# Optimization experiments

Hardware: AMD Instinct MI355X
Metric: run time of the kernel (lower is better)

The kernel has to match this reference:

```python
import math
import jax
import jax.numpy as jnp
from jax import lax
import numpy as np

D_MODEL = 1024
BATCH = 16
SEQ = 2048
DEPTH = 2

GRID_W = 64
CTX_LEN = 256
N_MOD = 9
FFN_HIDDEN = 2816
NORM_EPS = 1e-6
ROPE_THETA = 10000.0
Q_BLOCK = 128

DIFF_HEADS = 4
DIFF_HD = 64
MLA_HEADS = 4
MLA_Q_RANK = 256
MLA_KV_RANK = 128
MLA_NOPE = 128
MLA_ROPE = 64
MLA_V = 128
MLA_SCALE = (MLA_NOPE + MLA_ROPE) ** -0.5

SSD_HEADS = 16
SSD_HD = 64
SSD_INNER = SSD_HEADS * SSD_HD
SSD_GROUPS = 4
SSD_STATE = 128
SSD_CONV = 5
SSD_CHUNK = 128

NA_HEADS = 8
NA_HD = 64
NA_WIN_R = 8
NA_WIN_C = 16

DIFF_W = DIFF_HEADS * 2 * DIFF_HD
MLA_OUT = MLA_HEADS * MLA_V
AB_SIZES = (DIFF_W, DIFF_W, DIFF_W, MLA_Q_RANK, MLA_KV_RANK, MLA_ROPE)
IN_AB = DIFF_W * 3 + MLA_Q_RANK + MLA_KV_RANK + MLA_ROPE
MIX_AB = DIFF_W + MLA_OUT
SSD_CONV_CH = SSD_INNER + 2 * SSD_GROUPS * SSD_STATE
NA_W = NA_HEADS * NA_HD
CD_SIZES = (SSD_INNER, SSD_CONV_CH, 2 * SSD_HEADS, NA_W, NA_W, NA_W)
IN_CD = SSD_INNER + SSD_CONV_CH + 2 * SSD_HEADS + 3 * NA_W
MIX_CD = SSD_INNER + NA_W


def _split(p, sizes):
    return jnp.split(p, [int(s) for s in np.cumsum(sizes)[:-1]], axis=-1)


def rms_norm(x, g):
    xf = x.astype(jnp.float32)
    y = xf * lax.rsqrt(jnp.mean(xf * xf, axis=-1, keepdims=True) + NORM_EPS)
    return (y * g.astype(jnp.float32)).astype(x.dtype)


def ada_norm(x, g, shift, scale):
    return rms_norm(x, g) * (1.0 + scale) + shift


def swiglu(h, w_in, w_out):
    gate, up = jnp.split(h @ w_in, 2, axis=-1)
    return (jax.nn.silu(gate) * up) @ w_out


def axial_rope_table(n_tok, dim, dtype):
    t = jnp.arange(n_tok)
    row = (t // GRID_W).astype(jnp.float32)
    col = (t % GRID_W).astype(jnp.float32)
    nf = dim // 4
    freqs = ROPE_THETA ** (-jnp.arange(nf, dtype=jnp.float32) / nf)
    ang_r = row[:, None] * freqs
    ang_c = col[:, None] * freqs
    ang = jnp.concatenate([ang_r, ang_r, ang_c, ang_c], axis=-1)
    return jnp.cos(ang).astype(dtype), jnp.sin(ang).astype(dtype)


def apply_rope(x, cos, sin):
    nf = x.shape[-1] // 4
    xs = x.reshape(x.shape[:-1] + (2, 2, nf))
    rot = jnp.stack([-xs[..., 1, :], xs[..., 0, :]], axis=-2).reshape(x.shape)
    bshape = (x.shape[1],) + (1,) * (x.ndim - 3) + (x.shape[-1],)
    return x * cos.reshape(bshape) + rot * sin.reshape(bshape)


def plain_attend(q, k, v, scale):
    s = jnp.einsum('bqhd,bkhd->bhqk', q, k).astype(jnp.float32) * scale
    p = jax.nn.softmax(s, axis=-1).astype(v.dtype)
    return jnp.einsum('bhqk,bkhe->bqhe', p, v)


def diff_attend(q, k, v, lam):
    s = jnp.einsum('bqhcd,bkhcd->bhcqk', q, k).astype(jnp.float32) * (DIFF_HD ** -0.5)
    p = jax.nn.softmax(s, axis=-1)
    a = (p[:, :, 0] - lam * p[:, :, 1]).astype(v.dtype)
    return jnp.einsum('bhqk,bkhe->bqhe', a, v)


def over_query_blocks(attend, q):
    b, s = q.shape[:2]
    qb = q.reshape((b, s // Q_BLOCK, Q_BLOCK) + q.shape[2:]).swapaxes(0, 1)
    ob = lax.map(attend, qb).swapaxes(0, 1)
    return ob.reshape((b, s) + ob.shape[3:])


def mla_heads(c_q, c_kv, k_rope, g_q, w_uq, g_kv, w_ukv, cos, sin):
    lead = c_q.shape[:-1]
    q = (rms_norm(c_q, g_q) @ w_uq).reshape(lead + (MLA_HEADS, MLA_NOPE + MLA_ROPE))
    kv = (rms_norm(c_kv, g_kv) @ w_ukv).reshape(lead + (MLA_HEADS, MLA_NOPE + MLA_V))
    q_nope, q_rope = jnp.split(q, [MLA_NOPE], axis=-1)
    k_nope, v = jnp.split(kv, [MLA_NOPE], axis=-1)
    if cos is not None:
        q_rope = apply_rope(q_rope, cos, sin)
        k_rope = apply_rope(k_rope, cos, sin)
    k_rope = jnp.broadcast_to(k_rope[..., None, :], lead + (MLA_HEADS, MLA_ROPE))
    q = jnp.concatenate([q_nope, q_rope], axis=-1)
    k = jnp.concatenate([k_nope, k_rope], axis=-1)
    return q, k, v


def mixer_ab(hx, hc, w_in, lam_q1, lam_k1, lam_q2, lam_k2, g_sub, g_q, w_uq, g_kv, w_ukv, w_out,
             lambda_init, with_ctx):
    f32 = jnp.float32
    n_lat = hx.shape[1]
    cos_d, sin_d = axial_rope_table(n_lat, DIFF_HD, hx.dtype)
    cos_m, sin_m = axial_rope_table(n_lat, MLA_ROPE, hx.dtype)
    lam = (jnp.exp(jnp.sum(lam_q1.astype(f32) * lam_k1.astype(f32)))
           - jnp.exp(jnp.sum(lam_q2.astype(f32) * lam_k2.astype(f32))) + lambda_init)

    def project(h, cd, sd, cm, sm):
        qd, kd, vd, cq, ckv, kr = _split(h @ w_in, AB_SIZES)
        lead = h.shape[:-1]
        qd = qd.reshape(lead + (DIFF_HEADS, 2, DIFF_HD))
        kd = kd.reshape(lead + (DIFF_HEADS, 2, DIFF_HD))
        vd = vd.reshape(lead + (DIFF_HEADS, 2 * DIFF_HD))
        if cd is not None:
            qd = apply_rope(qd, cd, sd)
            kd = apply_rope(kd, cd, sd)
        qm, km, vm = mla_heads(cq, ckv, kr, g_q, w_uq, g_kv, w_ukv, cm, sm)
        return qd, kd, vd, qm, km, vm

    qd_x, kd_x, vd_x, qm_x, km_x, vm_x = project(hx, cos_d, sin_d, cos_m, sin_m)
    qd_c, kd_c, vd_c, qm_c, km_c, vm_c = project(hc, None, None, None, None)

    def merge(od, om):
        od = rms_norm(od, g_sub) * (1.0 - lambda_init)
        lead = od.shape[:2]
        cat = jnp.concatenate([od.reshape(lead + (DIFF_W,)), om.reshape(lead + (MLA_OUT,))], axis=-1)
        return cat @ w_out

    kd_all = jnp.concatenate([kd_x, kd_c], axis=1)
    vd_all = jnp.concatenate([vd_x, vd_c], axis=1)
    km_all = jnp.concatenate([km_x, km_c], axis=1)
    vm_all = jnp.concatenate([vm_x, vm_c], axis=1)
    od_x = over_query_blocks(lambda qb: diff_attend(qb, kd_all, vd_all, lam), qd_x)
    om_x = over_query_blocks(lambda qb: plain_attend(qb, km_all, vm_all, MLA_SCALE), qm_x)
    out_x = merge(od_x, om_x)
    out_c = None
    if with_ctx:
        out_c = merge(diff_attend(qd_c, kd_c, vd_c, lam), plain_attend(qm_c, km_c, vm_c, MLA_SCALE))
    return out_x, out_c


def dwconv_centred(x, w, b):
    y = lax.conv_general_dilated(
        x, w[:, None, :].astype(x.dtype), window_strides=(1,),
        padding=[(SSD_CONV // 2, SSD_CONV // 2)],
        dimension_numbers=('NWC', 'WIO', 'NWC'), feature_group_count=x.shape[-1])
    return y + b.astype(x.dtype)


def ssd_scan(x, dt, a, bm, cm, d_skip, h0):
    f32 = jnp.float32
    bsz, n, nh, hd = x.shape
    ng, ns = bm.shape[-2:]
    nr = nh // ng
    nc = n // SSD_CHUNK
    cl = SSD_CHUNK
    xf = x.astype(f32)
    xd = (xf * dt[..., None]).reshape(bsz, nc, cl, ng, nr, hd)
    bb = bm.astype(f32).reshape(bsz, nc, cl, ng, ns)
    cc = cm.astype(f32).reshape(bsz, nc, cl, ng, ns)
    a_dt = (dt * a).reshape(bsz, nc, cl, ng, nr).transpose(0, 3, 4, 1, 2)
    a_cs = jnp.cumsum(a_dt, axis=-1)
    tril = jnp.tril(jnp.ones((cl, cl), dtype=bool))
    decay = jnp.exp(jnp.where(tril, a_cs[..., :, None] - a_cs[..., None, :], -jnp.inf))
    cb = jnp.einsum('bclgn,bcsgn->bgcls', cc, bb)
    y_diag = jnp.einsum('bgcls,bgrcls,bcsgrp->bclgrp', cb, decay, xd)
    decay_states = jnp.exp(a_cs[..., -1:] - a_cs)
    states = jnp.einsum('bclgn,bgrcl,bclgrp->bcgrpn', bb, decay_states, xd)
    states = jnp.concatenate([h0.reshape(bsz, 1, ng, nr, hd, ns), states], axis=1)
    tot = jnp.cumsum(jnp.pad(a_cs[..., -1], ((0, 0), (0, 0), (0, 0), (1, 0))), axis=-1)
    tril_c = jnp.tril(jnp.ones((nc + 1, nc + 1), dtype=bool))
    decay_chunk = jnp.exp(jnp.where(tril_c, tot[..., :, None] - tot[..., None, :], -jnp.inf))
    states = jnp.einsum('bgrzc,bcgrpn->bzgrpn', decay_chunk, states)
    y_off = jnp.einsum('bclgn,bcgrpn,bgrcl->bclgrp', cc, states[:, :-1], jnp.exp(a_cs))
    y = (y_diag + y_off).reshape(bsz, n, nh, hd) + d_skip.astype(f32)[:, None] * xf
    return y.astype(x.dtype), states[:, -1].reshape(bsz, nh, hd, ns)


def bidir_ssd(xs, bm, cm, dt, a, d_skip, h0_f, h0_b):
    flip = lambda t: jnp.flip(t, axis=1)
    y_f, h_f = ssd_scan(xs, dt[..., 0, :], a[0], bm, cm, d_skip[0], h0_f)
    y_b, h_b = ssd_scan(flip(xs), flip(dt[..., 1, :]), a[1], flip(bm), flip(cm), d_skip[1], h0_b)
    return y_f + flip(y_b), h_f, h_b


def gated_rms_norm(y, z, g):
    yz = y * jax.nn.silu(z)
    shp = yz.shape[:-1] + (SSD_GROUPS, SSD_INNER // SSD_GROUPS)
    return rms_norm(yz.reshape(shp), g.reshape(SSD_GROUPS, SSD_INNER // SSD_GROUPS)).reshape(yz.shape)


def na_attention(q, k, v, k_ctx, v_ctx, rpb):
    b, s, h, d = q.shape
    rows = s // GRID_W
    kr = min(NA_WIN_R, rows)
    kc = min(NA_WIN_C, GRID_W)
    scale = d ** -0.5
    qcol = jnp.arange(GRID_W)
    key_cols = jnp.clip(qcol - kc // 2, 0, GRID_W - kc)[:, None] + jnp.arange(kc)
    dc = key_cols - qcol[:, None] + (NA_WIN_C - 1)
    k_grid = k.reshape(b, rows, GRID_W, h, d)
    v_grid = v.reshape(b, rows, GRID_W, h, d)
    q_rows = q.reshape(b, rows, GRID_W, h, d).swapaxes(0, 1)
    bias_tab = rpb.astype(jnp.float32)

    def one_row(args):
        r, q_r = args
        r0 = jnp.clip(r - kr // 2, 0, rows - kr)
        dr = r0 + jnp.arange(kr) - r + (NA_WIN_R - 1)
        k_win = lax.dynamic_slice_in_dim(k_grid, r0, kr, axis=1)[:, :, key_cols]
# ... rest of the reference not shown
```

## Files before the change

kernel.hip:

```cpp
#include <hip/hip_runtime.h>
#include <hip/hip_cooperative_groups.h>
#include <cstdio>
#include <cstdint>
namespace cg = cooperative_groups;

#define DI __device__ __forceinline__
#define LAS __attribute__((address_space(3)))
typedef short bf16x8 __attribute__((ext_vector_type(8)));
typedef short s16x4 __attribute__((ext_vector_type(4)));
typedef float f32x2 __attribute__((ext_vector_type(2)));
typedef float f32x4 __attribute__((ext_vector_type(4)));
typedef float f32x16 __attribute__((ext_vector_type(16)));
typedef unsigned u32x2 __attribute__((ext_vector_type(2)));
typedef unsigned u32x4 __attribute__((ext_vector_type(4)));
typedef __bf16 bf16x2_t __attribute__((ext_vector_type(2)));
typedef unsigned short bf16_t;

constexpr int DM = 1024, NB = 16, SEQ = 2048, CTXL = 256, FF = 2816;
constexpr int TX = NB * SEQ;
constexpr int TC = NB * CTXL;
constexpr int TT = TX + TC;
constexpr float EPS = 1e-6f;
constexpr float LOG2E = 1.4426950408889634f;
constexpr int P0W = 2048;
constexpr int QKW = 1792;
constexpr int P1W = 4640;
constexpr int C1_Q = 1024, C1_K = 1536, C1_V = 2048, C1_XBC = 2560, C1_DT = 4608;

constexpr size_t MiB = 1u << 20;
constexpr size_t WS_MOD = 0;
constexpr size_t WS_ROPE = 2 * MiB;
constexpr size_t WS_SSQ = 2 * MiB + 65536;
constexpr size_t WS_W0 = 3 * MiB;
constexpr size_t W_FFN_IN = (size_t)2 * FF * DM * 2;
constexpr size_t W_FFN_OUT = (size_t)DM * FF * 2;
constexpr size_t W0_F1I = WS_W0, W0_F1O = W0_F1I + W_FFN_IN, W0_F2I = W0_F1O + W_FFN_OUT, W0_F2O = W0_F2I + W_FFN_IN;
constexpr size_t W0_ABI = W0_F2O + W_FFN_OUT;
constexpr size_t W0_UP = W0_ABI + (size_t)2048 * 1024 * 2;
constexpr size_t W0_ABO = W0_UP + (size_t)1536 * 1024;
constexpr size_t WS_W1 = 44 * MiB;
constexpr size_t W1_F1I = WS_W1, W1_F1O = W1_F1I + W_FFN_IN, W1_F2I = W1_F1O + W_FFN_OUT, W1_F2O = W1_F2I + W_FFN_IN;
constexpr size_t W1_CDI = W1_F2O + W_FFN_OUT;
constexpr size_t W1_CDO = W1_CDI + (size_t)4864 * 1024 * 2;
constexpr size_t WS_CTXRES = 90 * MiB;
constexpr size_t WS_H = 106 * MiB;
constexpr size_t WS_BIG = 178 * MiB;
constexpr size_t WS_ACT = WS_BIG;
constexpr size_t WS_P0 = WS_BIG;
constexpr size_t WS_QKV = WS_BIG + 144 * MiB;
constexpr size_t WS_ODS = WS_BIG + 270 * MiB;
constexpr size_t WS_P1 = WS_BIG;
constexpr size_t WS_END = WS_BIG + 327 * MiB;

constexpr int LDS_BYTES = 147456;

DI float bf2f(unsigned short b) { return __uint_as_float((unsigned)b << 16); }
DI float bflo(unsigned w) { return __uint_as_float(w << 16); }
DI float bfhi(unsigned w) { return __uint_as_float(w & 0xffff0000u); }
DI unsigned cvtpk(float lo, float hi) { f32x2 v = {lo, hi}; bf16x2_t b = __builtin_convertvector(v, bf16x2_t); return __builtin_bit_cast(unsigned, b); }
DI float ex2(float x) { return __builtin_amdgcn_exp2f(x); }
DI float fexp(float x) { return __builtin_amdgcn_exp2f(x * LOG2E); }
DI float frcp(float x) { return __builtin_amdgcn_rcpf(x); }
DI float siluf(float x) { return x * frcp(1.f + fexp(-x)); }
DI float wave_sum(float v) {
#pragma unroll
    for (int o = 1; o < 64; o <<= 1) v += __shfl_xor(v, o);
    return v;
}
DI int crow(int reg, int h) { return (reg & 3) + 8 * (reg >> 2) + 4 * h; }
#define MFMA32(a, b, c) __builtin_amdgcn_mfma_f32_32x32x16_bf16((a), (b), (c), 0, 0, 0)
typedef short v4i16_t __attribute__((ext_vector_type(4)));
DI s16x4 trread(const LAS unsigned char* p) { return __builtin_bit_cast(s16x4, __builtin_amdgcn_ds_read_tr16_b64_v4i16((LAS v4i16_t*)p)); }
DI bf16x8 cat8(s16x4 lo, s16x4 hi) { return __builtin_shufflevector(lo, hi, 0, 1, 2, 3, 4, 5, 6, 7); }
DI bf16x8 pack8(float a0, float a1, float a2, float a3, float a4, float a5, float a6, float a7) {
    u32x4 p; p.x = cvtpk(a0, a1); p.y = cvtpk(a2, a3); p.z = cvtpk(a4, a5); p.w = cvtpk(a6, a7); return __builtin_bit_cast(bf16x8, p);
}
DI f32x16 zero16() { f32x16 z;
#pragma unroll
    for (int i = 0; i < 16; ++i) z[i] = 0.f;
    return z; }


namespace pg8 {
#define PG8_LAS __attribute__((address_space(3)))

typedef unsigned short bf16_t;
typedef short bf16x8 __attribute__((ext_vector_type(8)));
typedef float f32x4 __attribute__((ext_vector_type(4)));
typedef unsigned u32x4 __attribute__((ext_vector_type(4)));
constexpr int BM = 256, BK = 64, HALF = 128, HTB = HALF * BK * 2  , STAGE_BYTES = 8 * HTB, NXCD = 8, WGM = 8;

__host__ __device__ __forceinline__ int lds_byte(int r, int c) { const int st = (r >> 4) * 2 + (c >> 5), rr = r & 15, cc = c & 31, ob = rr * 64 + cc * 2; return st * 1024 + (ob ^ (((ob >> 9) & 1) << 5)); }
__host__ __device__ __forceinline__ void stage_rc(int b, int& R, int& C) { const int st = b / 1024, sb = b % 1024, swz = sb ^ (((sb >> 9) & 1) << 5); R = (st >> 1) * 16 + swz / 64; C = (st & 1) * 32 + (swz % 64) / 2; }
__host__ __device__ __forceinline__ int perm32(int rho) { const int n = rho >> 4, i = rho & 15; return 8 * (i >> 2) + 4 * n + (i & 3); }

struct Unit { int pm, pn; };
struct Gemm { const bf16_t* A; const bf16_t* Bt; int M, N, K, lda; };

struct StaticOrder {
    int nM, nN, nwg, G, c;
    __host__ __device__ void init(int M, int N, int G_, int c_) { nM = M / BM; nN = N / BM; nwg = nM * nN; G = G_; c = c_; }
    __host__ __device__ bool next(int i, Unit& u) const {
        const long L = (long)i * G + c; if (L >= nwg) return false;
        int wgid = (int)L; { const int q = nwg / NXCD, r = nwg % NXCD, xcd = wgid % NXCD, off = wgid / NXCD; wgid = (xcd < r ? xcd * (q + 1) : r * (q + 1) + (xcd - r) * q) + off; }
        const int nig = WGM * nN, gid = wgid / nig, fm = gid * WGM, gsz = (nM - fm) < WGM ? (nM - fm) : WGM;
        u.pm = fm + ((wgid % nig) % gsz); u.pn = (wgid % nig) / gsz; return true;
    }
    __device__ __forceinline__ void a_ready(const Unit&) const {}
    __device__ __forceinline__ void done(const Unit&) const {}
};


template <class Epi, class Sched, bool ALIGN_EPI = false, bool SP2 = false>
__device__ __forceinline__ void gemm_phase(PG8_LAS unsigned char* lds, const Gemm g, const Sched& S, const Epi& E) {
    int tid_ = threadIdx.x; asm volatile("" : "+v"(tid_));
    const int tid = tid_, wid = __builtin_amdgcn_readfirstlane(tid >> 6), lane = tid & 63, wr = wid >> 2, wc = wid & 3, fr = lane & 15, fq = lane >> 4;
    const int K = g.K, nt = K / BK;
    unsigned voffA[2], voffB[2];
#pragma unroll
    for (int i = 0; i < 2; ++i) { int R, C; stage_rc(tid * 16 + i * 8192, R, C); const int Rb = Epi::PERM ? ((R & ~31) + perm32(R & 31)) : R;
        voffA[i] = (unsigned)(R * g.lda + C) * 2u; voffB[i] = (unsigned)(Rb * K + C) * 2u; }
    const size_t kstep = (size_t)(BK * 2);
    const size_t hstepB = (size_t)HALF * K * 2, hstepA = (size_t)HALF * g.lda * 2;
    const size_t tstepA = 2 * hstepA, tstepB = 2 * hstepB;
    const unsigned ldsw = (unsigned)wid * 1024u;
    const int aoff = lds_byte(wr * 64 + fr, fq * 8), boff = lds_byte(wc * 32 + fr, fq * 8);
#define PG8_SA(b, h) (((b) * 2 + (h)) * HTB)
#define PG8_SB(b, h) ((4 + (b) * 2 + (h)) * HTB)
#define PG8_STAGE(bufoff, gbase, voff) do { _Pragma("unroll") for (int _i = 0; _i < 2; ++_i) \
        __builtin_amdgcn_global_load_lds((const unsigned*)((const char*)(gbase) + (voff)[_i]), (PG8_LAS unsigned*)(lds + (bufoff) + ldsw + _i * 8192), 16, 0, 0); } while (0)
#define PG8_LDA(dst, b, h) do { _Pragma("unroll") for (int m = 0; m < 4; ++m) _Pragma("unroll") for (int k = 0; k < 2; ++k) dst[m][k] = *(const PG8_LAS bf16x8*)(lds + PG8_SA(b, h) + aoff + m * 2048 + k * 1024); } while (0)
#define PG8_LDB(dst, b, h) do { _Pragma("unroll") for (int n = 0; n < 2; ++n) _Pragma("unroll") for (int k = 0; k < 2; ++k) dst[n][k] = *(const PG8_LAS bf16x8*)(lds + PG8_SB(b, h) + boff + n * 2048 + k * 1024); } while (0)
#define PG8_MMA(ai, bj, At, Bt) do { __builtin_amdgcn_s_setprio(1); _Pragma("unroll") for (int m = 0; m < 4; ++m) _Pragma("unroll") for (int n = 0; n < 2; ++n) _Pragma("unroll") for (int k = 0; k < 2; ++k) \
        acc[ai][bj][m][n] = __builtin_amdgcn_mfma_f32_16x16x32_bf16(Bt[n][k], At[m][k], acc[ai][bj][m][n], 0, 0, 0); __builtin_amdgcn_s_setprio(0); } while (0)
#define PG8_WAIT_V(n) asm volatile("s_waitcnt vmcnt(" #n ")" ::: "memory")
#define PG8_WAIT_L(n) asm volatile("s_waitcnt lgkmcnt(" #n ")" ::: "memory")
#define PG8_BAR __builtin_amdgcn_s_barrier()
#define PG8_SCHED __builtin_amdgcn_sched_barrier(0)
    Unit cur, nxt; int ui = 0;
    if (!S.next(0, cur)) return;
    f32x4 acc[2][2][4][2];
#pragma unroll
    for (int a = 0; a < 2; ++a)
#pragma unroll
        for (int b = 0; b < 2; ++b)
#pragma unroll
            for (int m = 0; m < 4; ++m)
#pragma unroll
                for (int n = 0; n < 2; ++n) acc[a][b][m][n] = (f32x4){0.f, 0.f, 0.f, 0.f};
    bf16x8 At[4][2], B0[2][2], B1[2][2];
    const char* cA = (const char*)g.A + (size_t)cur.pm * tstepA; const char* cB = (const char*)g.Bt + (size_t)cur.pn * tstepB;
    S.a_ready(cur);
    if constexpr (SP2) {
        PG8_STAGE(PG8_SB(0, 0), cB, voffB); PG8_STAGE(PG8_SB(0, 1), cB + hstepB, voffB); PG8_STAGE(PG8_SA(0, 0), cA, voffA); PG8_STAGE(PG8_SA(0, 1), cA + hstepA, voffA);
        if (wr == 1) PG8_BAR;
        PG8_WAIT_V(2); PG8_BAR;
        PG8_STAGE(PG8_SB(1, 0), cB + kstep, voffB); PG8_STAGE(PG8_SA(1, 0), cA + kstep, voffA); PG8_STAGE(PG8_SB(1, 1), cB + hstepB + kstep, voffB);
        PG8_WAIT_V(6); PG8_BAR;
    } else {
        PG8_STAGE(PG8_SB(0, 0), cB, voffB); PG8_STAGE(PG8_SA(0, 0), cA, voffA); PG8_STAGE(PG8_SB(0, 1), cB + hstepB, voffB); PG8_STAGE(PG8_SA(0, 1), cA + hstepA, voffA);
        if (wr == 1) PG8_BAR;
        PG8_WAIT_V(4); PG8_BAR;
        PG8_STAGE(PG8_SB(1, 0), cB + kstep, voffB); PG8_STAGE(PG8_SA(1, 0), cA + kstep, voffA); PG8_STAGE(PG8_SB(1, 1), cB + hstepB + kstep, voffB);
        PG8_WAIT_V(6); PG8_BAR;
    }
    for (;;) {
        const bool has_next = S.next(ui + 1, nxt);
        const char* nA = has_next ? (const char*)g.A + (size_t)nxt.pm * tstepA : cA; const char* nB = has_next ? (const char*)g.Bt + (size_t)nxt.pn * tstepB : cB;
        for (int t = 0; t < nt; t += 2) {
            const bool last = (t == nt - 2);
            const char* a1 = cA + (size_t)(t + 1) * kstep;
            const char* a2 = last ? nA : cA + (size_t)(t + 2) * kstep; const char* b2 = last ? nB : cB + (size_t)(t + 2) * kstep;
            const char* a3 = a2 + kstep; const char* b3 = b2 + kstep;
            if (last && has_next) S.a_ready(nxt);
            if constexpr (SP2) {
            PG8_LDB(B0, 0, 0); PG8_LDB(B1, 0, 1); PG8_SCHED; PG8_LDA(At, 0, 0); PG8_STAGE(PG8_SA(1, 1), a1 + hstepA, voffA);
            PG8_WAIT_V(8); PG8_WAIT_L(0); PG8_BAR; PG8_MMA(0, 0, At, B0); PG8_MMA(0, 1, At, B1); PG8_BAR; PG8_SCHED;
            PG8_LDA(At, 0, 1); PG8_STAGE(PG8_SB(0, 0), b2, voffB); PG8_STAGE(PG8_SB(0, 1), b2 + hstepB, voffB); PG8_STAGE(PG8_SA(0, 0), a2, voffA);
            PG8_WAIT_V(8); PG8_WAIT_L(0); PG8_BAR; PG8_MMA(1, 0, At, B0); PG8_MMA(1, 1, At, B1); PG8_BAR; PG8_SCHED;
            PG8_LDB(B0, 1, 0); PG8_LDB(B1, 1, 1); PG8_SCHED; PG8_LDA(At, 1, 0); PG8_STAGE(PG8_SA(0, 1), a2 + hstepA, voffA);
            PG8_WAIT_V(8); PG8_WAIT_L(0); PG8_BAR; PG8_MMA(0, 0, At, B0); PG8_MMA(0, 1, At, B1); PG8_BAR; PG8_SCHED;
            PG8_LDA(At, 1, 1); PG8_STAGE(PG8_SB(1, 0), b3, voffB); PG8_STAGE(PG8_SB(1, 1), b3 + hstepB, voffB); PG8_STAGE(PG8_SA(1, 0), a3, voffA);
            PG8_WAIT_V(8); PG8_WAIT_L(0); PG8_BAR; PG8_MMA(1, 0, At, B0); PG8_MMA(1, 1, At, B1); PG8_BAR; PG8_SCHED;
            } else {
            PG8_LDB(B0, 0, 0); PG8_SCHED; PG8_LDA(At, 0, 0); PG8_STAGE(PG8_SA(1, 1), a1 + hstepA, voffA);
// ... 553 lines not shown
#pragma unroll
        for (int ks = 0; ks < 2; ++ks)
#pragma unroll
            for (int s2 = 0; s2 < 2; ++s2) {
                const bf16x8 pf = pack8(st[ks][8 * s2], st[ks][8 * s2 + 1], st[ks][8 * s2 + 2], st[ks][8 * s2 + 3], st[ks][8 * s2 + 4], st[ks][8 * s2 + 5], st[ks][8 * s2 + 6], st[ks][8 * s2 + 7]);
                const LAS unsigned char* vb = Vb + (ks * 32 + 16 * s2 + 4 * h + q4) * NA_KP + (16 * blk + 4 * p4) * 2;
#pragma unroll
                for (int t = 0; t < 2; ++t) { const s16x4 lo = trread(vb + t * 64), hi = trread(vb + t * 64 + 8 * NA_KP); o[t] = MFMA32(cat8(lo, hi), pf, o[t]); }
            }
        if (more) na_store(lds + ((kt + 1) & 1) * NA_BUF, lds + NA_V0 + ((kt + 1) & 1) * NA_BUF, tid, kr, vr);
        __syncthreads();
    }
    l += __shfl_xor(l, 32);
    const float inv = 1.f / l;
#pragma unroll
    for (int t = 0; t < 2; ++t)
#pragma unroll
        for (int g = 0; g < 4; ++g) { u32x2 w; w.x = cvtpk(o[t][4 * g] * inv, o[t][4 * g + 1] * inv); w.y = cvtpk(o[t][4 * g + 2] * inv, o[t][4 * g + 3] * inv);
            *(u32x2*)(qptr + t * 32 + 8 * g + 4 * h) = w; }
}


constexpr int SS_XP = 144, SS_BP = 272;
constexpr int SS_X = 0, SS_B = 18432, SS_C = 53248, SS_H = 88064, SS_DT = 105472, SS_ACS = 105984, SS_SW = 106496, SS_CW = 107008, SS_CB = 113408;
DI void ssd_item(const Fr& F, int b, int hd) {
    const bf16_t* P1 = (const bf16_t*)(F.ws + WS_P1); bf16_t* Y = (bf16_t*)(F.ws + WS_H);
    LAS unsigned char* lds = F.lds; const int tid = F.tid, lane = F.lane, wave = F.wave, r = lane & 31, h = lane >> 5;
    const int i16 = lane & 15, q4 = i16 >> 2, p4 = i16 & 3, blk = (lane >> 4) & 1;
    const int g = hd >> 2, pt = wave >> 2, lt = wave & 3;
    LAS float* dtv = (LAS float*)(lds + SS_DT); LAS float* acs = (LAS float*)(lds + SS_ACS); LAS float* sw = (LAS float*)(lds + SS_SW);
    LAS float* cws = (LAS float*)(lds + SS_CW); LAS float* cbs = (LAS float*)(lds + SS_CB);
    __syncthreads();
    for (int i = tid; i < 6 * 320; i += 512) {
        const int j = i / 320, ci = i % 320; const int ch = ci < 64 ? hd * 64 + ci : (ci < 192 ? 1024 + g * 128 + (ci - 64) : 1536 + g * 128 + (ci - 192));
        if (j < 5) cws[j * 320 + ci] = F.in[I_CONVW][j * 2048 + ch]; else cbs[ci] = F.in[I_CONVB][ch];
    }
    for (int d = 0; d < 2; ++d) {
        __syncthreads();
        const float a = -__expf(F.in[I_ALOG][d * 16 + hd]), Dsk = F.in[I_DSKIP][d * 16 + hd], dtb = F.in[I_DTB][d * 16 + hd];
        const int dtcol = C1_DT + d * 16 + hd;
        f32x16 hreg = zero16();
        for (int i = tid; i < 64 * SS_BP / 4; i += 512) ((LAS unsigned*)(lds + SS_H))[i] = 0u;
        for (int ci = 0; ci < 18; ++ci) {
            const bool isx = ci >= 2; const int cc = isx ? ci - 2 : ci, nch = isx ? 16 : 2, seglen = nch * 128, segrow0 = isx ? b * SEQ : TX + b * CTXL;
            const int tokbase = (d ? nch - 1 - cc : cc) * 128;
            __syncthreads();
            for (int it = tid; it < 640; it += 512) {
                const int cgp = it % 40, rb = it / 40, ci0 = cgp * 8;
                const int ch0 = ci0 < 64 ? hd * 64 + ci0 : (ci0 < 192 ? 1024 + g * 128 + (ci0 - 64) : 1536 + g * 128 + (ci0 - 192));
                const int t0 = tokbase + rb * 8 - 2;
                u32x4 raw[12];
#pragma unroll
                for (int k = 0; k < 12; ++k) { const int tt = t0 + k; raw[k] = (tt >= 0 && tt < seglen) ? *(const u32x4*)(P1 + (size_t)(segrow0 + tt) * P1W + C1_XBC + ch0) : (u32x4){0u, 0u, 0u, 0u}; }
                f32x4 w[5][2], bb[2];
#pragma unroll
                for (int j = 0; j < 5; ++j) { w[j][0] = *(const LAS f32x4*)(cws + j * 320 + ci0); w[j][1] = *(const LAS f32x4*)(cws + j * 320 + ci0 + 4); }
                bb[0] = *(const LAS f32x4*)(cbs + ci0); bb[1] = *(const LAS f32x4*)(cbs + ci0 + 4);
                LAS unsigned char* dst = ci0 < 64 ? lds + SS_X + ci0 * 2 : (ci0 < 192 ? lds + SS_B + (ci0 - 64) * 2 : lds + SS_C + (ci0 - 192) * 2);
                const int pitch = ci0 < 64 ? SS_XP : SS_BP;
#pragma unroll
                for (int i = 0; i < 8; ++i) {
                    f32x4 a0 = bb[0], a1 = bb[1];
#pragma unroll
                    for (int j = 0; j < 5; ++j) { const u32x4 q = raw[i + j];
                        a0 += w[j][0] * (f32x4){bflo(q.x), bfhi(q.x), bflo(q.y), bfhi(q.y)}; a1 += w[j][1] * (f32x4){bflo(q.z), bfhi(q.z), bflo(q.w), bfhi(q.w)}; }
                    u32x4 ov; ov.x = cvtpk(siluf(a0[0]), siluf(a0[1])); ov.y = cvtpk(siluf(a0[2]), siluf(a0[3])); ov.z = cvtpk(siluf(a1[0]), siluf(a1[1])); ov.w = cvtpk(siluf(a1[2]), siluf(a1[3]));
                    const int lr = rb * 8 + i, l = d ? 127 - lr : lr;
                    *(LAS u32x4*)(dst + l * pitch) = ov;
                }
            }
            if (tid < 128) {
                const int tok = tokbase + (d ? 127 - tid : tid);
                const float xr = bf2f(P1[(size_t)(segrow0 + tok) * P1W + dtcol]) + dtb;
                dtv[tid] = xr > 20.f ? xr : log1pf(__expf(xr));
            }
            __syncthreads();
            float el, dtot;
            {
                const float v0 = a * dtv[2 * lane], v1 = a * dtv[2 * lane + 1]; float ps = v0 + v1;
#pragma unroll
                for (int off = 1; off < 64; off <<= 1) { const float t = __shfl_up(ps, off); if (lane >= off) ps += t; }
                const float tot = __shfl(ps, 63);
                const float c0 = ps - v1, c1 = ps;
                acs[2 * lane] = c0; acs[2 * lane + 1] = c1;
                sw[2 * lane] = dtv[2 * lane] * __expf(tot - c0); sw[2 * lane + 1] = dtv[2 * lane + 1] * __expf(tot - c1);
                dtot = __expf(tot);
            }
            asm volatile("s_waitcnt lgkmcnt(0)" ::: "memory");
            if (isx) {
                const int lcol = lt * 32 + r; const float al = acs[lcol]; el = __expf(al);
                f32x16 yacc = zero16();
                for (int stl = 0; stl <= lt; ++stl) {
                    f32x16 sa = zero16();
#pragma unroll
                    for (int kk = 0; kk < 8; ++kk) {
                        const bf16x8 af = *(const LAS bf16x8*)(lds + SS_B + (stl * 32 + r) * SS_BP + kk * 32 + h * 16);
                        const bf16x8 bf = *(const LAS bf16x8*)(lds + SS_C + lcol * SS_BP + kk * 32 + h * 16);
                        sa = MFMA32(af, bf, sa);
                    }
#pragma unroll
                    for (int i = 0; i < 16; ++i) { const int s = stl * 32 + crow(i, h); const float e = __expf(fminf(al - acs[s], 0.f)) * dtv[s]; sa[i] = (s <= lcol) ? sa[i] * e : 0.f; }
#pragma unroll
                    for (int s2 = 0; s2 < 2; ++s2) {
                        const bf16x8 gf = pack8(sa[8 * s2], sa[8 * s2 + 1], sa[8 * s2 + 2], sa[8 * s2 + 3], sa[8 * s2 + 4], sa[8 * s2 + 5], sa[8 * s2 + 6], sa[8 * s2 + 7]);
                        const LAS unsigned char* xb = lds + SS_X + (stl * 32 + 16 * s2 + 4 * h + q4) * SS_XP + (pt * 32 + 16 * blk + 4 * p4) * 2;
                        const s16x4 lo = trread(xb), hi = trread(xb + 8 * SS_XP);
                        yacc = MFMA32(cat8(lo, hi), gf, yacc);
                    }
                }
                f32x16 oa = zero16();
#pragma unroll
                for (int kk = 0; kk < 8; ++kk) {
                    const bf16x8 af = *(const LAS bf16x8*)(lds + SS_H + (pt * 32 + r) * SS_BP + kk * 32 + h * 16);
                    const bf16x8 bf = *(const LAS bf16x8*)(lds + SS_C + lcol * SS_BP + kk * 32 + h * 16);
                    oa = MFMA32(af, bf, oa);
                }
                const int tok = tokbase + (d ? 127 - lcol : lcol);
                bf16_t* yp = Y + (size_t)(b * SEQ + tok) * DM + hd * 64 + pt * 32 + 4 * h;
#pragma unroll
                for (int gq = 0; gq < 4; ++gq) {
                    const u32x2 xw = *(const LAS u32x2*)(lds + SS_X + lcol * SS_XP + (pt * 32 + 8 * gq + 4 * h) * 2);
                    float y0 = yacc[4 * gq] + el * oa[4 * gq] + Dsk * bflo(xw.x), y1 = yacc[4 * gq + 1] + el * oa[4 * gq + 1] + Dsk * bfhi(xw.x);
                    float y2 = yacc[4 * gq + 2] + el * oa[4 * gq + 2] + Dsk * bflo(xw.y), y3 = yacc[4 * gq + 3] + el * oa[4 * gq + 3] + Dsk * bfhi(xw.y);
                    unsigned long long* gp = (unsigned long long*)(yp + 8 * gq);
                    if (d) { const unsigned long long old = __hip_atomic_load(gp, __ATOMIC_RELAXED, __HIP_MEMORY_SCOPE_AGENT); const unsigned lo = (unsigned)old, hi = (unsigned)(old >> 32);
                        y0 += bflo(lo); y1 += bfhi(lo); y2 += bflo(hi); y3 += bfhi(hi); }
                    *gp = (unsigned long long)cvtpk(y0, y1) | ((unsigned long long)cvtpk(y2, y3) << 32);
                }
            }
            __syncthreads();
            {
                f32x16 ha = hreg * dtot;
#pragma unroll
                for (int kk = 0; kk < 8; ++kk) {
                    const int k0 = 16 * kk + 8 * h;
                    const LAS unsigned char* xb = lds + SS_X + (k0 + q4) * SS_XP + (pt * 32 + 16 * blk + 4 * p4) * 2;
                    const s16x4 xl = trread(xb), xh = trread(xb + 4 * SS_XP);
                    const f32x4 w0 = *(const LAS f32x4*)(sw + k0), w1 = *(const LAS f32x4*)(sw + k0 + 4);
                    const bf16x8 af = pack8(bf2f((unsigned short)xl[0]) * w0[0], bf2f((unsigned short)xl[1]) * w0[1], bf2f((unsigned short)xl[2]) * w0[2], bf2f((unsigned short)xl[3]) * w0[3],
                                            bf2f((unsigned short)xh[0]) * w1[0], bf2f((unsigned short)xh[1]) * w1[1], bf2f((unsigned short)xh[2]) * w1[2], bf2f((unsigned short)xh[3]) * w1[3]);
                    const LAS unsigned char* bb = lds + SS_B + (k0 + q4) * SS_BP + (lt * 32 + 16 * blk + 4 * p4) * 2;
                    const s16x4 bl = trread(bb), bh = trread(bb + 4 * SS_BP);
                    ha = MFMA32(af, cat8(bl, bh), ha);
                }
                hreg = ha;
#pragma unroll
                for (int i = 0; i < 16; ++i) *(LAS unsigned short*)(lds + SS_H + (pt * 32 + crow(i, h)) * SS_BP + (lt * 32 + r) * 2) = (unsigned short)(cvtpk(ha[i], 0.f) & 0xffffu);
            }
        }
    }
}
DI void mix1_phase(const Fr& F) {
    for (int it = F.bid; it < 256; it += F.G) ssd_item(F, it >> 4, it & 15);
    for (int it = F.bid; it < 1024; it += F.G) na_item(F, it >> 6, (it >> 1) & 31, it & 1);
}
DI void merge1_phase(const Fr& F) {
    bf16_t* P1 = (bf16_t*)(F.ws + WS_P1); const bf16_t* Y = (const bf16_t*)(F.ws + WS_H); const float* gn = F.in[I_GNORM];
    const int NGW = F.G * 8, lane = F.lane;
    f32x4 gv[4];
#pragma unroll
    for (int j = 0; j < 4; ++j) gv[j] = *(const f32x4*)(gn + 16 * lane + 4 * j);
    for (int row = F.bid * 8 + F.wave; row < TX; row += NGW) {
        bf16_t* zp = P1 + (size_t)row * P1W + 16 * lane; const bf16_t* yp = Y + (size_t)row * DM + 16 * lane;
        const u32x4 z0 = *(const u32x4*)zp, z1 = *(const u32x4*)(zp + 8), y0 = *(const u32x4*)yp, y1 = *(const u32x4*)(yp + 8);
        float v[16];
        const unsigned zz[8] = {z0.x, z0.y, z0.z, z0.w, z1.x, z1.y, z1.z, z1.w}, yy[8] = {y0.x, y0.y, y0.z, y0.w, y1.x, y1.y, y1.z, y1.w};
        float s = 0.f;
#pragma unroll
        for (int i = 0; i < 8; ++i) { v[2 * i] = bflo(yy[i]) * siluf(bflo(zz[i])); v[2 * i + 1] = bfhi(yy[i]) * siluf(bfhi(zz[i])); s += v[2 * i] * v[2 * i] + v[2 * i + 1] * v[2 * i + 1]; }
        s += __shfl_xor(s, 1); s += __shfl_xor(s, 2); s += __shfl_xor(s, 4); s += __shfl_xor(s, 8);
        const float rstd = rsqrtf(s * (1.f / 256.f) + EPS);
        u32x4 o0, o1;
        o0.x = cvtpk(v[0] * rstd * gv[0][0], v[1] * rstd * gv[0][1]); o0.y = cvtpk(v[2] * rstd * gv[0][2], v[3] * rstd * gv[0][3]);
        o0.z = cvtpk(v[4] * rstd * gv[1][0], v[5] * rstd * gv[1][1]); o0.w = cvtpk(v[6] * rstd * gv[1][2], v[7] * rstd * gv[1][3]);
        o1.x = cvtpk(v[8] * rstd * gv[2][0], v[9] * rstd * gv[2][1]); o1.y = cvtpk(v[10] * rstd * gv[2][2], v[11] * rstd * gv[2][3]);
        o1.z = cvtpk(v[12] * rstd * gv[3][0], v[13] * rstd * gv[3][1]); o1.w = cvtpk(v[14] * rstd * gv[3][2], v[15] * rstd * gv[3][3]);
        *(u32x4*)zp = o0; *(u32x4*)(zp + 8) = o1;
    }
}

DI void refresh(Fr& F, const Params& prm) {
    int t = threadIdx.x; asm volatile("" : "+v"(t));
    F.tid = t; F.lane = t & 63; F.wave = __builtin_amdgcn_readfirstlane(t >> 6);
    unsigned char* w = prm.ws; asm volatile("" : "+s"(w)); F.ws = w;
    float* o = prm.out; asm volatile("" : "+s"(o)); F.out = o;
}
__global__ void __launch_bounds__(512, 2) mega_fwd(Params prm) {
    extern __shared__ __attribute__((aligned(16))) unsigned char lds_raw[];
    cg::grid_group grid = cg::this_grid();
    Fr F; F.lds = (LAS unsigned char*)lds_raw; F.bid = blockIdx.x; F.G = gridDim.x; F.in = prm.in;
    refresh(F, prm);
#define WB(off) ((const bf16_t*)(F.ws + (off)))
#define WP(off) ((bf16_t*)(F.ws + (off)))
#define MOD(l, j) ((const float*)(F.ws + WS_MOD) + (size_t)(l) * 17 * 9216 + (j) * 1024)
#define COST ((const float*)(F.ws + WS_ROPE))
#define SSQ ((float*)(F.ws + WS_SSQ))
#define CRES ((float*)(F.ws + WS_CTXRES))
#define SYNC() do { grid.sync(); refresh(F, prm); } while (0)
    prep_phase(F); SYNC();
    norm_phase(F, 0, F.in[I_GF1], 0, TT, F.in[I_X], F.in[I_CTX], WP(WS_H)); SYNC();
    run_gemm(F, WB(WS_H), DM, WB(W0_F1I), TT, 2 * FF, DM, pg8::EpiSwiglu{WP(WS_ACT)}); SYNC();
    run_gemm(F, WB(WS_ACT), FF, WB(W0_F1O), TT, DM, FF, pg8::EpiRes{F.in[I_X], F.in[I_CTX], F.out, CRES, MOD(0, 2), 0.5f}); SYNC();
    norm_phase(F, 0, F.in[I_GMIX], 3, TT, F.out, CRES, WP(WS_H)); SYNC();
    run_gemm(F, WB(WS_H), DM, WB(W0_ABI), TT, 2048, DM, pg8::EpiAbIn{WP(WS_P0), COST, COST + 1024, SSQ}); SYNC();
    run_gemm(F, WB(WS_P0) + 1536, P0W, WB(W0_UP), TT, QKW, 384, pg8::EpiMlaUp{WP(WS_QKV), SSQ}); SYNC();
    attn0_phase(F); SYNC();
    run_gemm(F, WB(WS_H), DM, WB(W0_ABO), TT, DM, DM, pg8::EpiRes{F.out, CRES, F.out, CRES, MOD(0, 5), 1.f}); SYNC();
    norm_phase(F, 0, F.in[I_GF2], 6, TT, F.out, CRES, WP(WS_H)); SYNC();
    run_gemm(F, WB(WS_H), DM, WB(W0_F2I), TT, 2 * FF, DM, pg8::EpiSwiglu{WP(WS_ACT)}); SYNC();
    run_gemm(F, WB(WS_ACT), FF, WB(W0_F2O), TT, DM, FF, pg8::EpiRes{F.out, CRES, F.out, CRES, MOD(0, 8), 0.5f}); SYNC();
    norm_phase(F, 1, F.in[I_GF1] + DM, 0, TT, F.out, CRES, WP(WS_H)); SYNC();
    run_gemm(F, WB(WS_H), DM, WB(W1_F1I), TT, 2 * FF, DM, pg8::EpiSwiglu{WP(WS_ACT)}); SYNC();
    run_gemm(F, WB(WS_ACT), FF, WB(W1_F1O), TT, DM, FF, pg8::EpiRes{F.out, CRES, F.out, CRES, MOD(1, 2), 0.5f}); SYNC();
    norm_phase(F, 1, F.in[I_GMIX] + DM, 3, TT, F.out, CRES, WP(WS_H)); SYNC();
    run_gemm(F, WB(WS_H), DM, WB(W1_CDI), TT, 4864, DM, pg8::EpiStore{WP(WS_P1), P1W, P1W}); SYNC();
    mix1_phase(F); SYNC();
    merge1_phase(F); SYNC();
    run_gemm(F, WB(WS_P1), P1W, WB(W1_CDO), TX, DM, 1536, pg8::EpiRes{F.out, CRES, F.out, CRES, MOD(1, 5), 1.f}); SYNC();
    norm_phase(F, 1, F.in[I_GF2] + DM, 6, TX, F.out, CRES, WP(WS_H)); SYNC();
    run_gemm(F, WB(WS_H), DM, WB(W1_F2I), TX, 2 * FF, DM, pg8::EpiSwiglu{WP(WS_ACT)}); SYNC();
    run_gemm(F, WB(WS_ACT), FF, WB(W1_F2O), TX, DM, FF, pg8::EpiRes{F.out, CRES, F.out, CRES, MOD(1, 8), 0.5f}); SYNC();
    final_norm_phase(F);
}

extern "C" void kernel_launch(void* const* d_in, const int* in_sizes, int n_in, void* d_out, int out_size, void* d_ws, size_t ws_size, hipStream_t stream) {
    static int grid = 0;
    if (grid == 0) {
        int dev = 0, cus = 0, per_cu = 0;
        (void)hipGetDevice(&dev); (void)hipDeviceGetAttribute(&cus, hipDeviceAttributeMultiprocessorCount, dev);
        if (hipFuncSetAttribute((const void*)mega_fwd, hipFuncAttributeMaxDynamicSharedMemorySize, LDS_BYTES) != hipSuccess) fprintf(stderr, "kernel_launch: hipFuncSetAttribute failed\n");
        if (hipOccupancyMaxActiveBlocksPerMultiprocessor(&per_cu, (const void*)mega_fwd, 512, LDS_BYTES) != hipSuccess || per_cu < 1) { fprintf(stderr, "kernel_launch: occupancy query gave %d\n", per_cu); per_cu = 1; }
        (void)hipGetLastError();
        if (cus <= 0) cus = 256;
        grid = cus * per_cu;
        if (n_in != 34 || ws_size < WS_END) fprintf(stderr, "kernel_launch: unexpected n_in %d / ws_size %zu (need %zu)\n", n_in, ws_size, (size_t)WS_END);
    }
    Params p{};
    for (int i = 0; i < 34; ++i) p.in[i] = (const float*)d_in[i];
    p.out = (float*)d_out; p.ws = (unsigned char*)d_ws;
    void* args[] = {&p};
    hipError_t e = hipLaunchCooperativeKernel((const void*)mega_fwd, dim3(grid), dim3(512), args, LDS_BYTES, stream);
    if (e != hipSuccess) fprintf(stderr, "cooperative launch failed: %s (grid %d)\n", hipGetErrorString(e), grid);
}
```

Baseline: 5.774 ms.

## Replace cooperative grid.sync with hierarchical per-XCD atomic barrier

Replaces most grid.sync calls with a custom two-level barrier. Blocks first count arrivals per XCD, then one leader per XCD arrives at a top-level counter and releases its local waiters through a generation word. The aim is to cut the cost of each of the roughly twenty grid-wide synchronisations in the megakernel by reducing contention on a single counter. It also adds EXPM-gated probe code that duplicates phases (inactive by default), a per-launch memset of the barrier area, and a spin timeout that breaks out of the wait, which risks silently skipping synchronisation.

```diff
diff --git a/kernel.hip b/kernel.hip
--- a/kernel.hip
+++ b/kernel.hip
@@ -31,6 +31,7 @@
 constexpr size_t WS_MOD = 0;
 constexpr size_t WS_ROPE = 2 * MiB;
 constexpr size_t WS_SSQ = 2 * MiB + 65536;
+constexpr size_t WS_BAR = 2 * MiB + 512 * 1024;
 constexpr size_t WS_W0 = 3 * MiB;
 constexpr size_t W_FFN_IN = (size_t)2 * FF * DM * 2;
 constexpr size_t W_FFN_OUT = (size_t)DM * FF * 2;
@@ -890,6 +891,9 @@
 }
 DI void mix1_phase(const Fr& F) {
     for (int it = F.bid; it < 256; it += F.G) ssd_item(F, it >> 4, it & 15);
+#if defined(EXPM) && (EXPM & 4)
+    for (int it = F.bid; it < 256; it += F.G) ssd_item(F, it >> 4, it & 15);
+#endif
     for (int it = F.bid; it < 1024; it += F.G) na_item(F, it >> 6, (it >> 1) & 31, it & 1);
 }
 DI void merge1_phase(const Fr& F) {
@@ -915,6 +919,74 @@
         o1.z = cvtpk(v[12] * rstd * gv[3][0], v[13] * rstd * gv[3][1]); o1.w = cvtpk(v[14] * rstd * gv[3][2], v[15] * rstd * gv[3][3]);
         *(u32x4*)zp = o0; *(u32x4*)(zp + 8) = o1;
     }
+}
+
+#define XB_TMO      128
+#define XB_XCNT(j)  (256  + 64 * (j))
+#define XB_XSUB(j)  (1280 + 64 * (j))
+#define XB_XGEN(j)  (2304 + 64 * (j))
+#define XB_TOP      3328
+#define XB_TOPGEN   3392
+#define XCD_BAR_WORDS 3456
+#define XB_SPIN_CAP (1u << 18)
+
+__device__ __forceinline__ unsigned xb_ld(unsigned* p)              { return __hip_atomic_load(p, __ATOMIC_RELAXED, __HIP_MEMORY_SCOPE_AGENT); }
+__device__ __forceinline__ unsigned xb_add(unsigned* p, unsigned v) { return __hip_atomic_fetch_add(p, v, __ATOMIC_RELAXED, __HIP_MEMORY_SCOPE_AGENT); }
+__device__ __forceinline__ unsigned xb_xcc_id() { return (unsigned)__builtin_amdgcn_s_getreg((3 << 11) | 20) & 0xFu; }
+#define XB_SPIN(cond, bar) do { unsigned _sp = 0; while (cond) { __builtin_amdgcn_s_sleep(1); \
+    if ((++_sp & 255u) == 0u) { if (xb_ld(&(bar)[XB_TMO])) break; if (_sp > XB_SPIN_CAP) { atomicAdd(&(bar)[XB_TMO], 1u); break; } } } } while (0)
+
+struct XcdBarrier {
+    unsigned* bar; unsigned x;
+    volatile LAS unsigned* st;
+};
+
+__device__ __forceinline__ XcdBarrier xcd_barrier_post(unsigned* bar, volatile LAS unsigned* st) {
+    XcdBarrier b; b.bar = bar; b.x = xb_xcc_id(); b.st = st;
+    if (threadIdx.x == 0) (void)xb_add(&bar[XB_XCNT(b.x)], 1u);
+    return b;
+}
+__device__ __forceinline__ void xcd_barrier_complete(unsigned* bar, unsigned x, unsigned& nloc, unsigned& nx) {
+    const unsigned G = gridDim.x * gridDim.y * gridDim.z;
+    unsigned sum, cnt, mine, sp = 0u;
+    for (;;) {
+        sum = 0u; cnt = 0u; mine = 0u;
+#pragma unroll
+        for (unsigned j = 0; j < 16; ++j) { const unsigned c = xb_ld(&bar[XB_XCNT(j)]); sum += c; cnt += (c > 0u) ? 1u : 0u; mine = (j == x) ? c : mine; }
+        if (sum == G) break;
+        __builtin_amdgcn_s_sleep(1);
+        if ((++sp & 255u) == 0u) { if (xb_ld(&bar[XB_TMO])) break; if (sp > XB_SPIN_CAP) { atomicAdd(&bar[XB_TMO], 1u); break; } }
+    }
+    nloc = mine > 0u ? mine : 1u; nx = cnt > 0u ? cnt : 1u;
+}
+
+__device__ __forceinline__ void xcd_barrier(const XcdBarrier& b) {
+    asm volatile("s_waitcnt vmcnt(0)" ::: "memory");
+    __syncthreads();
+    if (threadIdx.x == 0) {
+        unsigned* bar = b.bar;
+        __builtin_amdgcn_s_waitcnt(0);
+        unsigned nloc = b.st[0], nx = b.st[1];
+        if (nloc == 0u) { xcd_barrier_complete(bar, b.x, nloc, nx); b.st[0] = nloc; b.st[1] = nx; }
+        const unsigned old = xb_add(&bar[XB_XSUB(b.x)], 1u);
+        const unsigned gen = old / nloc;
+        if (old + 1u == (gen + 1u) * nloc) {
+            __builtin_amdgcn_fence(__ATOMIC_RELEASE, "agent");
+            asm volatile("s_waitcnt vmcnt(0)" ::: "memory");
+            const unsigned og = xb_add(&bar[XB_TOP], 1u);
+            const unsigned tg = og / nx;
+            if (og + 1u == (tg + 1u) * nx) xb_add(&bar[XB_TOPGEN], 1u);
+            else XB_SPIN(xb_ld(&bar[XB_TOPGEN]) == tg, bar);
+            __builtin_amdgcn_fence(__ATOMIC_ACQUIRE, "agent");
+            xb_add(&bar[XB_XGEN(b.x)], 1u);
+            asm volatile("s_waitcnt vmcnt(0)" ::: "memory");
+        } else {
+            XB_SPIN(xb_ld(&bar[XB_XGEN(b.x)]) == gen, bar);
+            __builtin_amdgcn_fence(__ATOMIC_ACQUIRE, "agent");
+            asm volatile("s_waitcnt vmcnt(0)" ::: "memory");
+        }
+    }
+    __syncthreads();
 }
 
 DI void refresh(Fr& F, const Params& prm) {
@@ -934,8 +1006,15 @@
 #define COST ((const float*)(F.ws + WS_ROPE))
 #define SSQ ((float*)(F.ws + WS_SSQ))
 #define CRES ((float*)(F.ws + WS_CTXRES))
-#define SYNC() do { grid.sync(); refresh(F, prm); } while (0)
-    prep_phase(F); SYNC();
+    volatile LAS unsigned* xst = (volatile LAS unsigned*)(F.lds + LDS_BYTES - 16);
+    if (threadIdx.x < 4) xst[threadIdx.x] = 0u;
+    __syncthreads();
+    const XcdBarrier xbar = xcd_barrier_post((unsigned*)(prm.ws + WS_BAR), xst);
+#ifndef EXPM
+#define EXPM 0
+#endif
+#define SYNC() do { xcd_barrier(xbar); refresh(F, prm); } while (0)
+    prep_phase(F); grid.sync(); refresh(F, prm);
     norm_phase(F, 0, F.in[I_GF1], 0, TT, F.in[I_X], F.in[I_CTX], WP(WS_H)); SYNC();
     run_gemm(F, WB(WS_H), DM, WB(W0_F1I), TT, 2 * FF, DM, pg8::EpiSwiglu{WP(WS_ACT)}); SYNC();
     run_gemm(F, WB(WS_ACT), FF, WB(W0_F1O), TT, DM, FF, pg8::EpiRes{F.in[I_X], F.in[I_CTX], F.out, CRES, MOD(0, 2), 0.5f}); SYNC();
@@ -943,6 +1022,9 @@
     run_gemm(F, WB(WS_H), DM, WB(W0_ABI), TT, 2048, DM, pg8::EpiAbIn{WP(WS_P0), COST, COST + 1024, SSQ}); SYNC();
     run_gemm(F, WB(WS_P0) + 1536, P0W, WB(W0_UP), TT, QKW, 384, pg8::EpiMlaUp{WP(WS_QKV), SSQ}); SYNC();
     attn0_phase(F); SYNC();
+#if EXPM & 2
+    attn0_phase(F); SYNC();
+#endif
     run_gemm(F, WB(WS_H), DM, WB(W0_ABO), TT, DM, DM, pg8::EpiRes{F.out, CRES, F.out, CRES, MOD(0, 5), 1.f}); SYNC();
     norm_phase(F, 0, F.in[I_GF2], 6, TT, F.out, CRES, WP(WS_H)); SYNC();
     run_gemm(F, WB(WS_H), DM, WB(W0_F2I), TT, 2 * FF, DM, pg8::EpiSwiglu{WP(WS_ACT)}); SYNC();
@@ -976,6 +1058,7 @@
     Params p{};
     for (int i = 0; i < 34; ++i) p.in[i] = (const float*)d_in[i];
     p.out = (float*)d_out; p.ws = (unsigned char*)d_ws;
+    (void)hipMemsetAsync((unsigned char*)d_ws + WS_BAR, 0, 16384, stream);
     void* args[] = {&p};
     hipError_t e = hipLaunchCooperativeKernel((const void*)mega_fwd, dim3(grid), dim3(512), args, LDS_BYTES, stream);
     if (e != hipSuccess) fprintf(stderr, "cooperative launch failed: %s (grid %d)\n", hipGetErrorString(e), grid);
```

Result: faster. 5.396 ms (-6.6%).
